# Performance work log

Hardware: AMD Instinct MI355X
Metric: run time of the kernel (lower is better)

Reference implementation:

```python
import math
import jax
import jax.numpy as jnp
from jax import lax

D_MODEL = 1024
BATCH = 8
SEQ = 8192
DEPTH = 2
DEC_BATCH = 16
DEC_SEQ = 16
PAST_LEN = 1024

CHUNK = 64
N_EVEN = (DEPTH + 1) // 2
N_ODD = DEPTH // 2
RMS_EPS = 1e-6
L2_EPS = 1e-6

S5_WIDTH = D_MODEL // 2
S5_GROUP = 16
S5_GROUPS = S5_WIDTH // S5_GROUP
S5_P = 64

GDN_DK = 128
GDN_DV = 128
GDN_HEADS = (D_MODEL - S5_WIDTH) // GDN_DV
GDN_QK = GDN_HEADS * GDN_DK
GDN_V = GDN_HEADS * GDN_DV
GDN_CONV = 4
GDN_CONV_CH = 2 * GDN_QK + GDN_V

OFF_QKV = S5_WIDTH
OFF_Z = OFF_QKV + GDN_CONV_CH
OFF_B = OFF_Z + GDN_V
OFF_A = OFF_B + GDN_HEADS
IN_COLS = OFF_A + GDN_HEADS
D_MIX_AB = S5_WIDTH + GDN_V

SWA_HEADS = 16
SWA_KV_HEADS = 4
SWA_GROUPS = SWA_HEADS // SWA_KV_HEADS
SWA_HEAD_DIM = 64
WINDOW = 128
WIN_CHUNKS = -(-WINDOW // CHUNK)
KV_WIN = min(WINDOW, PAST_LEN)

D_FF = -(-8 * D_MODEL // (3 * 256)) * 256


def rmsnorm(x, w):
    xf = x.astype(jnp.float32)
    y = xf * lax.rsqrt(jnp.mean(xf * xf, axis=-1, keepdims=True) + RMS_EPS)
    return (y * w.astype(jnp.float32)).astype(x.dtype)


def l2norm(x):
    return x * lax.rsqrt(jnp.sum(x * x, axis=-1, keepdims=True) + L2_EPS)


def swiglu(h, w_gate, w_up, w_down):
    return (jax.nn.silu(h @ w_gate) * (h @ w_up)) @ w_down


def s5_mixer(u, x0_re, x0_im, lam_re, lam_im, log_dt, b_re, b_im, c_re, c_im, d, w_glu, b_glu, chunk):
    f32 = jnp.float32
    bsz, L, _ = u.shape
    n = L // chunk
    uf = u.astype(f32).reshape(bsz, L, S5_GROUPS, S5_GROUP)
    lam = lax.complex(lam_re.astype(f32), lam_im.astype(f32))
    dt = jnp.exp(log_dt.astype(f32))[:, None]
    lam_bar = jnp.exp(lam * dt)
    b_bar = ((lam_bar - 1.0) / lam)[..., None] * lax.complex(b_re.astype(f32), b_im.astype(f32))
    c = lax.complex(c_re.astype(f32), c_im.astype(f32))
    a_blk = jnp.broadcast_to(lam_bar, (bsz, chunk, S5_GROUPS, S5_P))

    def combine(e1, e2):
        a1, b1 = e1
        a2, b2 = e2
        return a1 * a2, a2 * b1 + b2

    def step(carry, u_blk):
        bu = jnp.einsum('gpc,btgc->btgp', b_bar, u_blk.astype(jnp.complex64))
        bu = bu.at[:, 0].add(lam_bar * carry)
        _, xs = lax.associative_scan(combine, (a_blk, bu), axis=1)
        y_blk = jnp.einsum('gcp,btgp->btgc', c, xs).real
        return xs[:, -1], y_blk

    x0 = lax.complex(x0_re.astype(f32), x0_im.astype(f32))
    u_blocks = jnp.moveaxis(uf.reshape(bsz, n, chunk, S5_GROUPS, S5_GROUP), 1, 0)
    x_last, y = lax.scan(step, x0, u_blocks)
    y = jnp.moveaxis(y, 0, 1).reshape(bsz, L, S5_GROUPS, S5_GROUP)
    y = y + d.astype(f32).reshape(S5_GROUPS, S5_GROUP) * uf
    y = y.reshape(bsz, L, S5_WIDTH).astype(u.dtype)
    z = jax.nn.gelu(y)
    out = z * jax.nn.sigmoid(z @ w_glu + b_glu)
    return out, x_last.real, x_last.imag


def causal_conv(x, buf, w):
    L = x.shape[1]
    xp = jnp.concatenate([buf.astype(x.dtype), x], axis=1)
    y = xp[:, 0:L] * w[0]
    for j in range(1, GDN_CONV):
        y = y + xp[:, j:j + L] * w[j]
    return y, xp[:, -(GDN_CONV - 1):]


def gated_delta_chunked(q, k, v, g, beta, s0, chunk):
    bsz, L, H, _ = q.shape
    n = L // chunk

    def blk(t):
        t = t.reshape((bsz, n, chunk, H) + t.shape[3:])
        return jnp.moveaxis(t, 3, 1)

    q, k, v, g, beta = blk(q), blk(k), blk(v), blk(g), blk(beta)
    gc = jnp.cumsum(g, axis=-1)
    idx = jnp.arange(chunk)
    incl = idx[:, None] >= idx[None, :]
    strict = idx[:, None] > idx[None, :]
    decay = jnp.exp(jnp.where(incl, gc[..., :, None] - gc[..., None, :], -jnp.inf))
    kb = k * beta[..., None]
    a_mat = jnp.where(strict, jnp.einsum('bhnid,bhnjd->bhnij', kb, k) * decay, 0.0)
    eye = jnp.eye(chunk, dtype=q.dtype)
    t_inv = lax.linalg.triangular_solve(a_mat + eye, jnp.broadcast_to(eye, a_mat.shape),
                                        left_side=True, lower=True, unit_diagonal=True)
    gexp = jnp.exp(gc)[..., None]
    u_val = t_inv @ (v * beta[..., None])
    w_key = t_inv @ (kb * gexp)
    q_dec = q * gexp
    attn = jnp.einsum('bhnid,bhnjd->bhnij', q, k) * decay
    k_dec = k * jnp.exp(gc[..., -1:] - gc)[..., None]
    g_last = jnp.exp(gc[..., -1])

    def step(s, xs):
        u_c, w_c, q_c, a_c, k_c, gl = xs
        v_new = u_c - w_c @ s
        o = q_c @ s + a_c @ v_new
        s = s * gl[..., None, None] + jnp.swapaxes(k_c, -1, -2) @ v_new
        return s, o

    xs = tuple(jnp.moveaxis(t, 2, 0) for t in (u_val, w_key, q_dec, attn, k_dec, g_last))
    s_fin, o = lax.scan(step, s0, xs)
    o = jnp.moveaxis(jnp.moveaxis(o, 0, 2), 1, 3).reshape(bsz, L, H, -1)
    return o, s_fin


def gdn_mixer(qkv, z, b, a, conv_buf, s0, conv_w, a_log, dt_bias, norm_w, chunk):
    f32 = jnp.float32
    bsz, L, _ = qkv.shape
    y, new_buf = causal_conv(qkv, conv_buf, conv_w)
    y = jax.nn.silu(y).astype(f32)
    q = l2norm(y[..., :GDN_QK].reshape(bsz, L, GDN_HEADS, GDN_DK)) * (GDN_DK ** -0.5)
    k = l2norm(y[..., GDN_QK:2 * GDN_QK].reshape(bsz, L, GDN_HEADS, GDN_DK))
    v = y[..., 2 * GDN_QK:].reshape(bsz, L, GDN_HEADS, GDN_DV)
    beta = jax.nn.sigmoid(b.astype(f32))
    g = -jnp.exp(a_log.astype(f32)) * jax.nn.softplus(a.astype(f32) + dt_bias.astype(f32))
    o, s_fin = gated_delta_chunked(q, k, v, g, beta, s0.astype(f32), chunk)
    o = rmsnorm(o, norm_w) * jax.nn.silu(z.astype(f32).reshape(bsz, L, GDN_HEADS, GDN_DV))
    return o.reshape(bsz, L, GDN_V).astype(qkv.dtype), s_fin, new_buf


def mixer_ab(h, x0_re, x0_im, s0, conv_buf, w_in, lam_re, lam_im, log_dt, b_re, b_im, c_re, c_im,
             d, w_glu, b_glu, conv_w, a_log, dt_bias, norm_w, w_out, chunk):
    proj = h @ w_in
    a_out, x_re, x_im = s5_mixer(proj[..., :OFF_QKV], x0_re, x0_im, lam_re, lam_im, log_dt,
                                 b_re, b_im, c_re, c_im, d, w_glu, b_glu, chunk)
    b_out, s_fin, new_buf = gdn_mixer(proj[..., OFF_QKV:OFF_Z], proj[..., OFF_Z:OFF_B],
                                      proj[..., OFF_B:OFF_A], proj[..., OFF_A:IN_COLS],
                                      conv_buf, s0, conv_w, a_log, dt_bias, norm_w, chunk)
    out = jnp.concatenate([a_out, b_out], axis=-1) @ w_out
    return out, x_re, x_im, s_fin, new_buf


def sink_softmax(scores, sinks):
    sk = jnp.broadcast_to(sinks.astype(jnp.float32).reshape(SWA_KV_HEADS, SWA_GROUPS, 1, 1),
                          scores.shape[:-1] + (1,))
    return jax.nn.softmax(jnp.concatenate([scores, sk], axis=-1), axis=-1)[..., :-1]


def swa_prompt(h, wq, wk, wv, sinks, wo):
    bsz, L, _ = h.shape
    n = L // CHUNK
    span = (WIN_CHUNKS + 1) * CHUNK
    q = (h @ wq).reshape(bsz, n, CHUNK, SWA_KV_HEADS, SWA_GROUPS, SWA_HEAD_DIM)
    k = (h @ wk).reshape(bsz, L, SWA_KV_HEADS, SWA_HEAD_DIM)
    v = (h @ wv).reshape(bsz, L, SWA_KV_HEADS, SWA_HEAD_DIM)
    pad = ((0, 0), (WIN_CHUNKS, 0), (0, 0), (0, 0), (0, 0))
    kp = jnp.pad(k.reshape(bsz, n, CHUNK, SWA_KV_HEADS, SWA_HEAD_DIM), pad)
    vp = jnp.pad(v.reshape(bsz, n, CHUNK, SWA_KV_HEADS, SWA_HEAD_DIM), pad)
    kband = jnp.concatenate([kp[:, j:j + n] for j in range(WIN_CHUNKS + 1)], axis=2)
    vband = jnp.concatenate([vp[:, j:j + n] for j in range(WIN_CHUNKS + 1)], axis=2)
    key_chunk = jnp.arange(n)[:, None] - WIN_CHUNKS + jnp.arange(span)[None, :] // CHUNK
    valid = key_chunk >= 0
    scores = jnp.einsum('bnqkgd,bnskd->bnkgqs', q, kband).astype(jnp.float32) * (SWA_HEAD_DIM ** -0.5)
    scores = jnp.where(valid[None, :, None, None, None, :], scores, -1e30)
    p = sink_softmax(scores, sinks).astype(vband.dtype)
    o = jnp.einsum('bnkgqs,bnskd->bnqkgd', p, vband).reshape(bsz, L, SWA_HEADS * SWA_HEAD_DIM)
    return o @ wo, k[:, -KV_WIN:], v[:, -KV_WIN:]


def swa_sample(h, cache_k, cache_v, wq, wk, wv, sinks, wo):
    bsz, L, _ = h.shape
    q = (h @ wq).reshape(bsz, L, SWA_KV_HEADS, SWA_GROUPS, SWA_HEAD_DIM)
    k_new = (h @ wk).reshape(bsz, L, SWA_KV_HEADS, SWA_HEAD_DIM)
    v_new = (h @ wv).reshape(bsz, L, SWA_KV_HEADS, SWA_HEAD_DIM)
    k_all = jnp.concatenate([cache_k.astype(k_new.dtype), k_new], axis=1)
    v_all = jnp.concatenate([cache_v.astype(v_new.dtype), v_new], axis=1)
    scores = jnp.einsum('bqkgd,bskd->bkgqs', q, k_all).astype(jnp.float32) * (SWA_HEAD_DIM ** -0.5)
    p = sink_softmax(scores, sinks).astype(v_all.dtype)
    o = jnp.einsum('bkgqs,bskd->bqkgd', p, v_all).reshape(bsz, L, SWA_HEADS * SWA_HEAD_DIM)
    return o @ wo, k_all[:, -KV_WIN:], v_all[:, -KV_WIN:]


def trunk(x, s5_re, s5_im, gdn_s, gdn_conv, kv_k, kv_v, p, is_prompt):
    chunk = CHUNK if is_prompt else x.shape[1]
    n_re, n_im, n_s, n_conv, n_k, n_v = [], [], [], [], [], []
# ... rest of the reference not shown
```

## Files before the change

kernel.hip:

```cpp
#include <hip/hip_runtime.h>
#include <hip/hip_cooperative_groups.h>
#include <cstdio>
namespace cg = cooperative_groups;

#define LAS __attribute__((address_space(3)))
typedef unsigned short bf16_t;
typedef short bf16x8 __attribute__((ext_vector_type(8)));
typedef short bf16x4 __attribute__((ext_vector_type(4)));
typedef float f32x4 __attribute__((ext_vector_type(4)));
typedef unsigned u32x4 __attribute__((ext_vector_type(4)));
typedef unsigned u32x2 __attribute__((ext_vector_type(2)));

constexpr int TP = 65536;
constexpr int TS = 256;
constexpr int T = TP + TS;
constexpr int DM = 1024;
constexpr int NCH = 4160;
constexpr int CRG = 4352;
constexpr int CRV = 4112;

constexpr size_t al256(size_t x) { return (x + 255) & ~(size_t)255; }
constexpr size_t WS_W1T = 0;
constexpr size_t WS_WGLU = WS_W1T + (size_t)2816 * 1024 * 2;
constexpr size_t WS_WOUT = WS_WGLU + (size_t)512 * 512 * 2;
// ... 360 lines not shown
    __syncthreads();
}

__device__ __forceinline__ void phase0(KPR p, LAS unsigned char* lds) {
    const int tid = ltid(), G = gridDim.x, bx = blockIdx.x, lane = tid & 63, wid = tid >> 6;
    for (int g = bx; g < 32; g += G) s5_gen_group(p, g, lds);
    {
        const float* nf = p.in[9]; const float* nm = p.in[8];
        const int shift = (bx + G - (32 % G)) % G;
        for (int it = shift; it < 5840; it += G) {
            int t = it; WDesc d;
            if (t < 656) d = WDesc{p.in[11], 2568, 1024, 2568, 0, 0, (bf16_t*)(p.ws + WS_W1T), nullptr};
            else if ((t -= 656) < 64) d = WDesc{p.in[20], 512, 512, 512, 0, 0, (bf16_t*)(p.ws + WS_WGLU), nullptr};
            else if ((t -= 64) < 256) d = WDesc{p.in[26], 1024, 1024, 1024, 0, 0, (bf16_t*)(p.ws + WS_WOUT), nullptr};
            else if ((t -= 256) < 704) d = WDesc{p.in[32], 2816, 1024, 2816, 0, 1, (bf16_t*)(p.ws + WS_WF1_0), nf};
            else if ((t -= 704) < 704) d = WDesc{p.in[33], 2816, 1024, 2816, 128, 1, (bf16_t*)(p.ws + WS_WF1_0), nf};
            else if ((t -= 704) < 704) d = WDesc{p.in[34], 1024, 2816, 1024, 0, 0, (bf16_t*)(p.ws + WS_WFD_0), nullptr};
            else if ((t -= 704) < 256) d = WDesc{p.in[27], 1024, 1024, 1024, 0, 0, (bf16_t*)(p.ws + WS_WQKV), nm + 1024};
            else if ((t -= 256) < 64) d = WDesc{p.in[28], 256, 1024, 256, 1024, 0, (bf16_t*)(p.ws + WS_WQKV), nm + 1024};
            else if ((t -= 64) < 64) d = WDesc{p.in[29], 256, 1024, 256, 1280, 0, (bf16_t*)(p.ws + WS_WQKV), nm + 1024};
            else if ((t -= 64) < 256) d = WDesc{p.in[31], 1024, 1024, 1024, 0, 0, (bf16_t*)(p.ws + WS_WO), nullptr};
            else if ((t -= 256) < 704) d = WDesc{p.in[32] + (size_t)1024 * 2816, 2816, 1024, 2816, 0, 1, (bf16_t*)(p.ws + WS_WF1_1), nf + 1024};
            else if ((t -= 704) < 704) d = WDesc{p.in[33] + (size_t)1024 * 2816, 2816, 1024, 2816, 128, 1, (bf16_t*)(p.ws + WS_WF1_1), nf + 1024};
            else { t -= 704; d = WDesc{p.in[34] + (size_t)2816 * 1024, 1024, 2816, 1024, 0, 0, (bf16_t*)(p.ws + WS_WFD_1), nullptr}; }
            wt_tile(d, t, (LAS float*)lds);
        }
    }
    {
        bf16_t* h0 = (bf16_t*)(p.ws + WS_R1); const float* nw = p.in[8];
        f32x4 wv[4];
#pragma unroll
        for (int i = 0; i < 4; ++i) wv[i] = *(const f32x4*)(nw + lane * 4 + i * 256);
        for (int r = bx * 8 + wid; r < T; r += G * 8) {
            const float* xp = (r < TP) ? p.in[0] + (size_t)r * 1024 : p.in[1] + (size_t)(r - TP) * 1024;
            f32x4 v[4]; float s = 0.f;
#pragma unroll
            for (int i = 0; i < 4; ++i) { v[i] = *(const f32x4*)(xp + lane * 4 + i * 256); s += (v[i][0] * v[i][0] + v[i][1] * v[i][1]) + (v[i][2] * v[i][2] + v[i][3] * v[i][3]); }
#pragma unroll
            for (int o = 32; o >= 1; o >>= 1) s += __shfl_xor(s, o);
            const float rs = rsqrtf(s * (1.0f / 1024.0f) + 1e-6f);
#pragma unroll
            for (int i = 0; i < 4; ++i) { const f32x4 y = v[i] * rs * wv[i]; u32x2 w; w.x = cvt_pk_bf16(y[0], y[1]); w.y = cvt_pk_bf16(y[2], y[3]); *(u32x2*)(h0 + (size_t)r * 1024 + lane * 4 + i * 256) = w; }
        }
    }
    {
        const size_t gt = (size_t)bx * 512 + tid, gs = (size_t)G * 512;
        float* sq = (float*)(p.ws + WS_SUMSQ); for (size_t i = gt; i < (size_t)4 * T; i += gs) sq[i] = 0.f;
        unsigned* wpad = (unsigned*)(p.ws + WS_W1T + (size_t)2568 * 1024 * 2); for (size_t i = gt; i < (size_t)248 * 512; i += gs) wpad[i] = 0u;
        const float* ck = p.in[6]; const float* cv = p.in[7]; float* ok = p.out + O_SK; float* ov = p.out + O_SV;
        for (size_t i = gt; i < (size_t)16 * 112 * 256; i += gs) { const size_t b = i / (112 * 256), rem = i - b * (112 * 256); ok[b * 32768 + rem] = ck[b * 32768 + 4096 + rem]; ov[b * 32768 + rem] = cv[b * 32768 + 4096 + rem]; }
    }
}

__device__ __forceinline__ void gdn_prep_item(KPR p, int ch, LAS unsigned char* lds) {
    const int tid = ltid(), lane = tid & 63, w = tid >> 6, fr = lane & 15, fq = lane >> 4;
    const bool samp = ch >= 4096; int b, h, n; int rowbase;
    if (!samp) { b = ch >> 9; h = (ch >> 7) & 3; n = ch & 127; rowbase = b * 8192 + n * 64; } else { const int s = ch - 4096; b = s >> 2; h = s & 3; n = 0; rowbase = TP + b * 16; }
    const int ntok = samp ? 16 : 64;
    LAS bf16_t* qn = (LAS bf16_t*)lds; LAS bf16_t* kn = qn + 64 * 136; LAS bf16_t* vv = kn + 64 * 136;
    LAS float* Am = (LAS float*)(lds + 3 * 17408); LAS float* gcs = Am + 4096; LAS float* betas = gcs + 64; LAS float* egc = betas + 64;
    const bf16_t* qkvraw = (const bf16_t*)(p.ws + WS_R2); const float* gates = (const float*)(p.ws + WS_GATES);
    unsigned char* cb = p.ws + WS_R3 + (size_t)ch * GDN_CH_BYTES;
    bf16_t* o_uT = (bf16_t*)cb; bf16_t* o_w = (bf16_t*)(cb + 16384); bf16_t* o_qd = (bf16_t*)(cb + 32768); bf16_t* o_kdT = (bf16_t*)(cb + 49152); bf16_t* o_attn = (bf16_t*)(cb + 65536);
#ifndef NO_S1
    {
        const int tok = tid >> 3, seg = tid & 7; const float* cw = p.in[22]; const float* cst = p.in[5];
#pragma unroll
        for (int part = 0; part < 3; ++part) {
            const int cbase = part * 512 + h * 128 + seg * 16; float y[16];
#pragma unroll
            for (int i = 0; i < 16; ++i) y[i] = 0.f;
            if (tok < ntok) {
#pragma unroll
                for (int j = 0; j < 4; ++j) { const int ti = tok - 3 + j; const int tabs = n * 64 + ti; float xv[16];
                    if (tabs >= 0) { const u32x4 a0 = *(const u32x4*)(qkvraw + (size_t)(rowbase + ti) * 1536 + cbase), a1 = *(const u32x4*)(qkvraw + (size_t)(rowbase + ti) * 1536 + cbase + 8);
                        f32x4 t0, t1, t2, t3; unpack8(a0, t0, t1); unpack8(a1, t2, t3);
#pragma unroll
                        for (int i = 0; i < 4; ++i) { xv[i] = t0[i]; xv[4 + i] = t1[i]; xv[8 + i] = t2[i]; xv[12 + i] = t3[i]; } }
                    else if (samp) { const float* sp = cst + (size_t)(b * 3 + 3 + tabs) * 1536 + cbase;
#pragma unroll
                        for (int i = 0; i < 16; ++i) xv[i] = sp[i]; }
                    else {
#pragma unroll
                        for (int i = 0; i < 16; ++i) xv[i] = 0.f; }
#pragma unroll
                    for (int i = 0; i < 16; ++i) y[i] += xv[i] * cw[j * 1536 + cbase + i]; }
#pragma unroll
                for (int i = 0; i < 16; ++i) y[i] = silu_f(y[i]);
            }
            float sc = 1.0f;
            if (part < 2) { float ss = 0.f;
#pragma unroll
                for (int i = 0; i < 16; ++i) ss += y[i] * y[i];
                ss += __shfl_xor(ss, 1); ss += __shfl_xor(ss, 2); ss += __shfl_xor(ss, 4);
                sc = rsqrtf(ss + 1e-6f); if (part == 0) sc *= 0.08838834764831845f; }
            LAS bf16_t* dst = (part == 0 ? qn : (part == 1 ? kn : vv)) + tok * 136 + seg * 16;
            u32x4 w0, w1; w0.x = cvt_pk_bf16(y[0] * sc, y[1] * sc); w0.y = cvt_pk_bf16(y[2] * sc, y[3] * sc); w0.z = cvt_pk_bf16(y[4] * sc, y[5] * sc); w0.w = cvt_pk_bf16(y[6] * sc, y[7] * sc);
            w1.x = cvt_pk_bf16(y[8] * sc, y[9] * sc); w1.y = cvt_pk_bf16(y[10] * sc, y[11] * sc); w1.z = cvt_pk_bf16(y[12] * sc, y[13] * sc); w1.w = cvt_pk_bf16(y[14] * sc, y[15] * sc);
            *(LAS u32x4*)dst = w0; *(LAS u32x4*)(dst + 8) = w1;
        }
    }
#endif
    if (tid < 64) { float gg = 0.f, be = 0.f;
        if (tid < ntok) { const float a = gates[(size_t)(rowbase + tid) * 8 + 4 + h], bb = gates[(size_t)(rowbase + tid) * 8 + h];
            const float xs = a + p.in[24][h]; const float sp = xs > 20.f ? xs : log1pf(expf(xs)); gg = -expf(p.in[23][h]) * sp; be = 1.0f / (1.0f + expf(-bb)); }
        float gc = gg;
#pragma unroll
        for (int o = 1; o < 64; o <<= 1) { const float v = __shfl_up(gc, o); if (lane >= o) gc += v; }
        gcs[tid] = gc; betas[tid] = be; egc[tid] = expf(gc);
        if (tid == 63) ((float*)(p.ws + WS_GL))[ch] = expf(gc); }
    __syncthreads();
#ifndef NO_S3
    {
        const int rt = w & 3, kind = w >> 2; LAS bf16_t* am = kind ? qn : kn;
        bf16x8 af[4];
#pragma unroll
        for (int ks = 0; ks < 4; ++ks) af[ks] = *(const LAS bf16x8*)(am + (16 * rt + fr) * 136 + 32 * ks + 8 * fq);
#pragma unroll
        for (int ct = 0; ct < 4; ++ct) {
            f32x4 acc = (f32x4){0.f, 0.f, 0.f, 0.f};
            if (ct <= rt) {
#pragma unroll
                for (int ks = 0; ks < 4; ++ks) { const bf16x8 bfr = *(const LAS bf16x8*)(kn + (16 * ct + fr) * 136 + 32 * ks + 8 * fq); acc = __builtin_amdgcn_mfma_f32_16x16x32_bf16(af[ks], bfr, acc, 0, 0, 0); } }
            const int col = 16 * ct + fr; const float gcc = gcs[col];
#pragma unroll
            for (int j = 0; j < 4; ++j) { const int row = 16 * rt + 4 * fq + j; const float dec = __expf(fminf(gcs[row] - gcc, 0.f));
                if (kind == 0) Am[row * 64 + col] = (row > col) ? betas[row] * acc[j] * dec : 0.f;
                else o_attn[row * 64 + col] = f2bf((row >= col) ? acc[j] * dec : 0.f); }
        }
    }
#endif
    __syncthreads();
#ifndef NO_S4
    int vz = 0; asm volatile("" : "+v"(vz));
    if (tid < 256) {
        const int c = tid; const bool isu = c < 128; const int cc = isu ? c : c - 128; LAS bf16_t* srcm = isu ? vv : kn;
        LAS float* AmV = Am + vz; LAS float* beV = betas + vz; LAS float* egV = egc + vz;
        float X[64];
#pragma unroll
        for (int i = 0; i < 64; ++i) {
            float r = bf2f(srcm[i * 136 + cc]) * beV[i]; if (!isu) r *= egV[i];
            float pa[4] = {0.f, 0.f, 0.f, 0.f};
#pragma unroll
            for (int j4 = 0; j4 < (i + 3) / 4; ++j4) { const f32x4 a4 = *(const LAS f32x4*)(AmV + i * 64 + j4 * 4);
#pragma unroll
                for (int jj = 0; jj < 4; ++jj) { if (j4 * 4 + jj < i) pa[jj] += a4[jj] * X[j4 * 4 + jj]; } }
            r -= (pa[0] + pa[1]) + (pa[2] + pa[3]);
            asm volatile("" : "+v"(r) :: "memory"); X[i] = r; }
        if (isu) {
#pragma unroll
            for (int i8 = 0; i8 < 8; ++i8) { u32x4 wv; wv.x = cvt_pk_bf16(X[i8 * 8], X[i8 * 8 + 1]); wv.y = cvt_pk_bf16(X[i8 * 8 + 2], X[i8 * 8 + 3]); wv.z = cvt_pk_bf16(X[i8 * 8 + 4], X[i8 * 8 + 5]); wv.w = cvt_pk_bf16(X[i8 * 8 + 6], X[i8 * 8 + 7]);
                *(u32x4*)(o_uT + cc * 64 + i8 * 8) = wv; } }
        else {
#pragma unroll
            for (int i = 0; i < 64; ++i) o_w[i * 128 + cc] = f2bf(X[i]); }
    } else {
        const int c = tid - 256;
        LAS float* gcV = gcs + vz; LAS float* egV = egc + vz;
        if (c < 128) { const float gl_ = gcV[63];
#pragma unroll
            for (int i8 = 0; i8 < 8; ++i8) { float v[8];
#pragma unroll
                for (int e = 0; e < 8; ++e) { const int tk = i8 * 8 + e; v[e] = bf2f(kn[tk * 136 + c]) * __expf(gl_ - gcV[tk]); }
                u32x4 wv; wv.x = cvt_pk_bf16(v[0], v[1]); wv.y = cvt_pk_bf16(v[2], v[3]); wv.z = cvt_pk_bf16(v[4], v[5]); wv.w = cvt_pk_bf16(v[6], v[7]);
                *(u32x4*)(o_kdT + c * 64 + i8 * 8) = wv; } }
        else { const int cc = c - 128;
#pragma unroll 8
            for (int i = 0; i < 64; ++i) o_qd[i * 128 + cc] = f2bf(bf2f(qn[i * 136 + cc]) * egV[i]); }
    }
#endif
    __syncthreads();
}

struct GFrag { bf16x8 Aw[4], Aq[4], Aa[2], Ak[2]; bf16x4 u[2]; float gl; };
__device__ __forceinline__ void gdn_load(GFrag& f, const unsigned char* ws, int ch, int w, int sl, int fr, int fq) {
    const unsigned char* cb = ws + WS_R3 + (size_t)ch * GDN_CH_BYTES;
    const bf16_t* uT = (const bf16_t*)cb; const bf16_t* wm = (const bf16_t*)(cb + 16384); const bf16_t* qd = (const bf16_t*)(cb + 32768); const bf16_t* kdT = (const bf16_t*)(cb + 49152); const bf16_t* at = (const bf16_t*)(cb + 65536);
    if (w < 4) {
#pragma unroll
        for (int ks = 0; ks < 4; ++ks) { f.Aw[ks] = *(const bf16x8*)(wm + (16 * w + fr) * 128 + 32 * ks + 8 * fq); f.Aq[ks] = *(const bf16x8*)(qd + (16 * w + fr) * 128 + 32 * ks + 8 * fq); }
#pragma unroll
        for (int k2 = 0; k2 < 2; ++k2) f.Aa[k2] = *(const bf16x8*)(at + (16 * w + fr) * 64 + 32 * k2 + 8 * fq);
#pragma unroll
        for (int dt = 0; dt < 2; ++dt) f.u[dt] = *(const bf16x4*)(uT + (sl * 32 + 16 * dt + fr) * 64 + 16 * w + 4 * fq);
    }
#pragma unroll
    for (int k2 = 0; k2 < 2; ++k2) f.Ak[k2] = *(const bf16x8*)(kdT + (16 * w + fr) * 64 + 32 * k2 + 8 * fq);
    f.gl = ((const float*)(ws + WS_GL))[ch];
}
__device__ __forceinline__ void gdn_step(const GFrag& cur, f32x4 (&accS)[2], LAS unsigned char* ST, LAS unsigned char* VN, bf16_t* gorow, int ntok, int w, int fr, int fq) {
    f32x4 accO[2];
    if (w < 4) {
        f32x4 accV[2];
#pragma unroll
        for (int dt = 0; dt < 2; ++dt) { accV[dt] = (f32x4){0.f, 0.f, 0.f, 0.f}; accO[dt] = (f32x4){0.f, 0.f, 0.f, 0.f}; }
#pragma unroll
        for (int ks = 0; ks < 4; ++ks)
#pragma unroll
            for (int dt = 0; dt < 2; ++dt) { const bf16x8 bs = *(const LAS bf16x8*)(ST + (16 * dt + fr) * 272 + (32 * ks + 8 * fq) * 2);
                accV[dt] = __builtin_amdgcn_mfma_f32_16x16x32_bf16(cur.Aw[ks], bs, accV[dt], 0, 0, 0); accO[dt] = __builtin_amdgcn_mfma_f32_16x16x32_bf16(cur.Aq[ks], bs, accO[dt], 0, 0, 0); }
#pragma unroll
        for (int dt = 0; dt < 2; ++dt) { const float v0 = bf2f((bf16_t)cur.u[dt][0]) - accV[dt][0], v1 = bf2f((bf16_t)cur.u[dt][1]) - accV[dt][1], v2 = bf2f((bf16_t)cur.u[dt][2]) - accV[dt][2], v3 = bf2f((bf16_t)cur.u[dt][3]) - accV[dt][3];
            u32x2 wv; wv.x = cvt_pk_bf16(v0, v1); wv.y = cvt_pk_bf16(v2, v3); *(LAS u32x2*)(VN + (16 * dt + fr) * 144 + (16 * w + 4 * fq) * 2) = wv; }
    }
    LDS_BARRIER();
    if (w < 4) {
#pragma unroll
        for (int dt = 0; dt < 2; ++dt) {
#pragma unroll
            for (int k2 = 0; k2 < 2; ++k2) { const bf16x8 bv = *(const LAS bf16x8*)(VN + (16 * dt + fr) * 144 + (32 * k2 + 8 * fq) * 2); accO[dt] = __builtin_amdgcn_mfma_f32_16x16x32_bf16(cur.Aa[k2], bv, accO[dt], 0, 0, 0); }
#pragma unroll
            for (int j = 0; j < 4; ++j) { const int tok = 16 * w + 4 * fq + j; if (tok < ntok) gorow[(size_t)tok * 512 + 16 * dt] = f2bf(accO[dt][j]); } }
    }
#pragma unroll
    for (int d2 = 0; d2 < 2; ++d2) { accS[d2] = accS[d2] * cur.gl;
#pragma unroll
        for (int k2 = 0; k2 < 2; ++k2) { const bf16x8 bv = *(const LAS bf16x8*)(VN + (16 * d2 + fr) * 144 + (32 * k2 + 8 * fq) * 2); accS[d2] = __builtin_amdgcn_mfma_f32_16x16x32_bf16(cur.Ak[k2], bv, accS[d2], 0, 0, 0); }
        u32x2 wv; wv.x = cvt_pk_bf16(accS[d2][0], accS[d2][1]); wv.y = cvt_pk_bf16(accS[d2][2], accS[d2][3]);
        *(LAS u32x2*)(ST + (16 * d2 + fr) * 272 + (16 * w + 4 * fq) * 2) = wv; }
    LDS_BARRIER();
}
__device__ __forceinline__ void gdn_chain_item(KPR p, int item, LAS unsigned char* lds) {
    const int tid = ltid(), lane = tid & 63, w = __builtin_amdgcn_readfirstlane(tid >> 6), fr = lane & 15, fq = lane >> 4;
// ... 140 lines not shown
#pragma unroll
                for (int qt = 0; qt < 2; ++qt) oacc[dd][qt] = __builtin_amdgcn_mfma_f32_16x16x32_bf16(vf, pf[qt], oacc[dd][qt], 0, 0, 0); } }
    }
#pragma unroll
    for (int qt = 0; qt < 2; ++qt) { const int tok = 32 * th + 16 * qt + fr;
        if (tok < nq) {
#pragma unroll
            for (int dd = 0; dd < 4; ++dd) { u32x2 wv; wv.x = cvt_pk_bf16(oacc[dd][qt][0], oacc[dd][qt][1]); wv.y = cvt_pk_bf16(oacc[dd][qt][2], oacc[dd][qt][3]);
                *(u32x2*)(AO + (size_t)(qrow0 + tok) * 1024 + head * 64 + 16 * dd + 4 * fq) = wv; } } }
    __syncthreads();
}

__global__ void __launch_bounds__(512) fwd_kernel(Params p_arg) {
    extern __shared__ __attribute__((aligned(16))) unsigned char lds_raw[];
    LAS unsigned char* lds = (LAS unsigned char*)lds_raw;
    cg::grid_group grid = cg::this_grid();
    const int G = gridDim.x, bx = blockIdx.x, tid = threadIdx.x;
    const int lo = p_arg.ph_lo, hi = p_arg.ph_hi;
#ifndef PHMASK
#define PHMASK 0x7fff
#endif
#define IN(k) (((PHMASK >> (k)) & 1) && lo <= (k) && (k) < hi)
    unsigned* const barctr = (unsigned*)(p_arg.ws + WS_BAR); unsigned nbar = 0;
#define GRIDBAR() do { __syncthreads(); ++nbar; \
        if (tid == 0) { const unsigned target = nbar * (unsigned)G; __builtin_amdgcn_fence(__ATOMIC_RELEASE, "agent"); __hip_atomic_fetch_add(barctr, 1u, __ATOMIC_RELAXED, __HIP_MEMORY_SCOPE_AGENT); \
            while (__hip_atomic_load(barctr, __ATOMIC_RELAXED, __HIP_MEMORY_SCOPE_AGENT) < target) __builtin_amdgcn_s_sleep(1); \
            __builtin_amdgcn_fence(__ATOMIC_ACQUIRE, "agent"); } \
        __syncthreads(); } while (0)
#define SEAM(k) do { if (IN(k) && IN((k) + 1)) { if ((k) <= CG_SEAMS) grid.sync(); else GRIDBAR(); } } while (0)
#define PHASE_BEGIN(k) _Pragma("unroll 1") for (int rep_ = 0; rep_ < ((((REP_MASK) >> (k)) & 1) ? 2 : 1); ++rep_) { if (rep_) GRIDBAR();
#define PHASE_END }
#define R1 ((bf16_t*)(p.ws + WS_R1))
#define R2 ((bf16_t*)(p.ws + WS_R2))
#define ACT ((bf16_t*)(p.ws + WS_R3))
#define ZG ((bf16_t*)(p.ws + WS_R3 + GDN_BYTES))
#define XB ((bf16_t*)(p.ws + WS_R4))
#define GO XB
#define ZS5 (XB + (size_t)T * 512)
#define UCAT ((bf16_t*)(p.ws + WS_R5))
#define SUMSQ ((float*)(p.ws + WS_SUMSQ))
#define GATES ((float*)(p.ws + WS_GATES))
    PHASE_BEGIN(0)
    if (IN(0)) { KPR p = *launder_kp(); phase0(p, lds); }
    PHASE_END
    SEAM(0);
    PHASE_BEGIN(1)
    if (IN(1)) { KPR p = *launder_kp(); pg8::Gemm g{R1, (const bf16_t*)(p.ws + WS_W1T), 1024, 1024, 1024}; pg8::StaticOrder S; S.init(T, 2816, G, bx); Epi1 E{UCAT, R2, ZG, GATES}; pg8::gemm_phase(lds, g, S, E); }
    PHASE_END
    SEAM(1);
    PHASE_BEGIN(2)
    if (IN(2)) { KPR p = *launder_kp();
        { pg8::Gemm g{UCAT, (const bf16_t*)(p.ws + WS_HT), 384, 256, 256}; pg8::GroupOrder S{G, bx}; EpiS E{(float*)(p.ws + WS_R1)}; pg8::gemm_phase(lds, g, S, E); }
        __syncthreads();
        for (int ch = bx; ch < NCH; ch += G) gdn_prep_item(p, ch, lds);
        for (int i = bx * 512 + tid; i < 24 * 3 * 1536; i += G * 512) { const int c = i % 1536, j = (i / 1536) % 3, b = i / 4608;
            if (b < 8) p.out[O_PCONV + (size_t)(b * 3 + j) * 1536 + c] = bf2f(R2[(size_t)(b * 8192 + 8189 + j) * 1536 + c]);
            else p.out[O_SCONV + (size_t)((b - 8) * 3 + j) * 1536 + c] = bf2f(R2[(size_t)(TP + (b - 8) * 16 + 13 + j) * 1536 + c]); }
    }
    PHASE_END
    SEAM(2);
    PHASE_BEGIN(3)
    if (IN(3)) { KPR p = *launder_kp();
        for (int it = bx; it < 480; it += G) {
#ifdef REP_SUB
            if (rep_ == 1 && ((REP_SUB == 1) != (it < 128))) continue;
#endif
            if (it < 128) gdn_chain_item(p, it, lds);
            else if (it < 160) s5_scan_prompt(p, it - 128);
            else if (it < 416) gdn_chain_item(p, it - 160 + 128, lds);
            else s5_scan_sample(p, it - 416);
        }
    }
    PHASE_END
    SEAM(3);
    PHASE_BEGIN(4)
    if (IN(4)) { KPR p = *launder_kp();
        { pg8::Gemm g{UCAT, (const bf16_t*)(p.ws + WS_KGT), 384, 384, 384}; pg8::GroupOrder S{G, bx}; EpiY E{UCAT, p.in[19], ZS5}; pg8::gemm_phase(lds, g, S, E); }
        const float* nw = p.in[25];
        { const int l16 = tid & 15; const f32x4 w0 = *(const f32x4*)(nw + l16 * 8), w1 = *(const f32x4*)(nw + l16 * 8 + 4);
          const size_t gstride = ((size_t)G * 512) >> 4;
          for (size_t gi0 = ((size_t)bx * 512 + tid) >> 4; gi0 < (size_t)T * 4; gi0 += 4 * gstride) {
            u32x4 ow[4], zw[4];
#pragma unroll
            for (int q = 0; q < 4; ++q) { const size_t gi = gi0 + q * gstride; if (gi < (size_t)T * 4) { const size_t r = gi >> 2; const int h = (int)(gi & 3);
                ow[q] = *(const u32x4*)(GO + r * 512 + h * 128 + l16 * 8); zw[q] = *(const u32x4*)(ZG + r * 512 + h * 128 + l16 * 8); } else { ow[q] = (u32x4){0u, 0u, 0u, 0u}; zw[q] = ow[q]; } }
#pragma unroll
            for (int q = 0; q < 4; ++q) { const size_t gi = gi0 + q * gstride; const size_t r = gi >> 2; const int h = (int)(gi & 3);
                f32x4 o0, o1, z0, z1; unpack8(ow[q], o0, o1); unpack8(zw[q], z0, z1);
                float s = (o0[0] * o0[0] + o0[1] * o0[1]) + (o0[2] * o0[2] + o0[3] * o0[3]) + (o1[0] * o1[0] + o1[1] * o1[1]) + (o1[2] * o1[2] + o1[3] * o1[3]);
                s += __shfl_xor(s, 1); s += __shfl_xor(s, 2); s += __shfl_xor(s, 4); s += __shfl_xor(s, 8);
                const float rs = rsqrtf(s * (1.0f / 128.0f) + 1e-6f);
                f32x4 y0, y1;
#pragma unroll
                for (int j = 0; j < 4; ++j) { y0[j] = o0[j] * rs * w0[j] * silu_f(z0[j]); y1[j] = o1[j] * rs * w1[j] * silu_f(z1[j]); }
                if (gi < (size_t)T * 4) *(u32x4*)(R1 + r * 1024 + 512 + h * 128 + l16 * 8) = pack8(y0, y1); } } }
    }
    PHASE_END
    SEAM(4);
    PHASE_BEGIN(5)
    if (IN(5)) { KPR p = *launder_kp(); pg8::Gemm g{ZS5, (const bf16_t*)(p.ws + WS_WGLU), 512, 512, 512}; pg8::StaticOrder S; S.init(T, 512, G, bx); EpiGlu E{ZS5, p.in[21], R1}; pg8::gemm_phase(lds, g, S, E); }
    PHASE_END
    SEAM(5);
    PHASE_BEGIN(6)
    if (IN(6)) { KPR p = *launder_kp(); pg8::Gemm g{R1, (const bf16_t*)(p.ws + WS_WOUT), 1024, 1024, 1024}; pg8::StaticOrder S; S.init(T, 1024, G, bx); EpiRes E{p.in[0], p.in[1], XB, SUMSQ}; pg8::gemm_phase(lds, g, S, E); }
    PHASE_END
    SEAM(6);
    PHASE_BEGIN(7)
// ... 64 lines not shown
```

Measured before the change: 4.809 ms.

## Double-buffer GDN prep so the next chunk's conv overlaps the triangular solve

The per-chunk GDN prep loop becomes a software-pipelined phase with two LDS buffers. The upper 256 threads build the next chunk's depthwise conv, SiLU and L2-norm tiles into the spare buffer while the lower 256 threads run the serial WY triangular solve on the current chunk. The conv stage is also rewritten so each thread handles 4 channels over 8 tokens with a sliding register window, reusing loaded rows instead of re-reading each input 4 times. The cost is doubled LDS for the q/k/v tiles and more register pressure from the raw buffers.

```diff
diff --git a/kernel.hip b/kernel.hip
--- a/kernel.hip
+++ b/kernel.hip
@@ -436,123 +436,134 @@
     }
 }
 
-__device__ __forceinline__ void gdn_prep_item(KPR p, int ch, LAS unsigned char* lds) {
+struct GdnItem { int b, h, n, rowbase, ntok; bool samp; };
+__device__ __forceinline__ GdnItem gdn_decode(int ch) { GdnItem it; it.samp = ch >= 4096;
+    if (!it.samp) { it.b = ch >> 9; it.h = (ch >> 7) & 3; it.n = ch & 127; it.rowbase = it.b * 8192 + it.n * 64; it.ntok = 64; } else { const int s = ch - 4096; it.b = s >> 2; it.h = s & 3; it.n = 0; it.rowbase = TP + it.b * 16; it.ntok = 16; }
+    return it; }
+__device__ __forceinline__ void gdn_s1(KPR p, int ch, LAS unsigned char* buf, int t) {
+    const GdnItem it = gdn_decode(ch); const int h = it.h, b = it.b, n = it.n, rowbase = it.rowbase, ntok = it.ntok; const bool samp = it.samp;
+    LAS bf16_t* qn = (LAS bf16_t*)buf; LAS bf16_t* kn = qn + 64 * 136; LAS bf16_t* vv = kn + 64 * 136;
+    const bf16_t* qkvraw = (const bf16_t*)(p.ws + WS_R2); const float* cw = p.in[22]; const float* cst = p.in[5];
+    const int cg = t & 31, t0 = (t >> 5) * 8;
+    u32x2 raw[3][11];
+#pragma unroll
+    for (int part = 0; part < 3; ++part) { const int cbase = part * 512 + h * 128 + cg * 4;
+#pragma unroll
+        for (int jj = 0; jj < 11; ++jj) { const int ti = t0 - 3 + jj, tabs = n * 64 + ti; raw[part][jj] = (u32x2){0u, 0u};
+            if (ti < ntok) {
+                if (tabs >= 0) raw[part][jj] = *(const u32x2*)(qkvraw + (size_t)(rowbase + ti) * 1536 + cbase);
+                else if (samp) { const f32x4 f = *(const f32x4*)(cst + (size_t)(b * 3 + 3 + tabs) * 1536 + cbase); raw[part][jj].x = cvt_pk_bf16(f[0], f[1]); raw[part][jj].y = cvt_pk_bf16(f[2], f[3]); } } }
+    }
+#pragma unroll
+    for (int part = 0; part < 3; ++part) {
+        f32x4 xr[11]; f32x4 cwp[4];
+#pragma unroll
+        for (int j = 0; j < 4; ++j) cwp[j] = *(const f32x4*)(cw + j * 1536 + part * 512 + h * 128 + cg * 4);
+#pragma unroll
+        for (int jj = 0; jj < 11; ++jj) xr[jj] = (f32x4){bflo(raw[part][jj].x), bfhi(raw[part][jj].x), bflo(raw[part][jj].y), bfhi(raw[part][jj].y)};
+        LAS bf16_t* dstm = (part == 0 ? qn : (part == 1 ? kn : vv)) + cg * 4;
+        f32x4 y[8]; float ss[8];
+#pragma unroll
+        for (int tk = 0; tk < 8; ++tk) { const int tok = t0 + tk;
+            y[tk] = xr[tk] * cwp[0] + xr[tk + 1] * cwp[1] + xr[tk + 2] * cwp[2] + xr[tk + 3] * cwp[3];
+            if (tok >= ntok) y[tk] = (f32x4){0.f, 0.f, 0.f, 0.f};
+#pragma unroll
+            for (int e = 0; e < 4; ++e) y[tk][e] = silu_f(y[tk][e]);
+            ss[tk] = (y[tk][0] * y[tk][0] + y[tk][1] * y[tk][1]) + (y[tk][2] * y[tk][2] + y[tk][3] * y[tk][3]); }
+        if (part < 2) {
+#pragma unroll
+            for (int o = 1; o < 32; o <<= 1)
+#pragma unroll
+                for (int tk = 0; tk < 8; ++tk) ss[tk] += __shfl_xor(ss[tk], o); }
+#pragma unroll
+        for (int tk = 0; tk < 8; ++tk) { float sc = 1.0f;
+            if (part < 2) { sc = rsqrtf(ss[tk] + 1e-6f); if (part == 0) sc *= 0.08838834764831845f; }
+            u32x2 wv; wv.x = cvt_pk_bf16(y[tk][0] * sc, y[tk][1] * sc); wv.y = cvt_pk_bf16(y[tk][2] * sc, y[tk][3] * sc);
+            *(LAS u32x2*)(dstm + (t0 + tk) * 136) = wv; }
+    }
+}
+__device__ __forceinline__ void gdn_prep_phase(KPR p, LAS unsigned char* lds, int bx, int G) {
     const int tid = ltid(), lane = tid & 63, w = tid >> 6, fr = lane & 15, fq = lane >> 4;
-    const bool samp = ch >= 4096; int b, h, n; int rowbase;
-    if (!samp) { b = ch >> 9; h = (ch >> 7) & 3; n = ch & 127; rowbase = b * 8192 + n * 64; } else { const int s = ch - 4096; b = s >> 2; h = s & 3; n = 0; rowbase = TP + b * 16; }
-    const int ntok = samp ? 16 : 64;
-    LAS bf16_t* qn = (LAS bf16_t*)lds; LAS bf16_t* kn = qn + 64 * 136; LAS bf16_t* vv = kn + 64 * 136;
-    LAS float* Am = (LAS float*)(lds + 3 * 17408); LAS float* gcs = Am + 4096; LAS float* betas = gcs + 64; LAS float* egc = betas + 64;
-    const bf16_t* qkvraw = (const bf16_t*)(p.ws + WS_R2); const float* gates = (const float*)(p.ws + WS_GATES);
-    unsigned char* cb = p.ws + WS_R3 + (size_t)ch * GDN_CH_BYTES;
-    bf16_t* o_uT = (bf16_t*)cb; bf16_t* o_w = (bf16_t*)(cb + 16384); bf16_t* o_qd = (bf16_t*)(cb + 32768); bf16_t* o_kdT = (bf16_t*)(cb + 49152); bf16_t* o_attn = (bf16_t*)(cb + 65536);
-#ifndef NO_S1
-    {
-        const int tok = tid >> 3, seg = tid & 7; const float* cw = p.in[22]; const float* cst = p.in[5];
-#pragma unroll
-        for (int part = 0; part < 3; ++part) {
-            const int cbase = part * 512 + h * 128 + seg * 16; float y[16];
-#pragma unroll
-            for (int i = 0; i < 16; ++i) y[i] = 0.f;
-            if (tok < ntok) {
-#pragma unroll
-                for (int j = 0; j < 4; ++j) { const int ti = tok - 3 + j; const int tabs = n * 64 + ti; float xv[16];
-                    if (tabs >= 0) { const u32x4 a0 = *(const u32x4*)(qkvraw + (size_t)(rowbase + ti) * 1536 + cbase), a1 = *(const u32x4*)(qkvraw + (size_t)(rowbase + ti) * 1536 + cbase + 8);
-                        f32x4 t0, t1, t2, t3; unpack8(a0, t0, t1); unpack8(a1, t2, t3);
-#pragma unroll
-                        for (int i = 0; i < 4; ++i) { xv[i] = t0[i]; xv[4 + i] = t1[i]; xv[8 + i] = t2[i]; xv[12 + i] = t3[i]; } }
-                    else if (samp) { const float* sp = cst + (size_t)(b * 3 + 3 + tabs) * 1536 + cbase;
-#pragma unroll
-                        for (int i = 0; i < 16; ++i) xv[i] = sp[i]; }
-                    else {
-#pragma unroll
-                        for (int i = 0; i < 16; ++i) xv[i] = 0.f; }
-#pragma unroll
-                    for (int i = 0; i < 16; ++i) y[i] += xv[i] * cw[j * 1536 + cbase + i]; }
-#pragma unroll
-                for (int i = 0; i < 16; ++i) y[i] = silu_f(y[i]);
+    LAS float* Am = (LAS float*)(lds + 2 * 52224); LAS float* gcs = Am + 4096; LAS float* betas = gcs + 64; LAS float* egc = betas + 64;
+    const float* gates = (const float*)(p.ws + WS_GATES);
+    int ch = bx; if (ch >= NCH) return;
+    if (tid >= 256) gdn_s1(p, ch, lds, tid - 256);
+    for (int k = 0;; ++k) {
+        LAS unsigned char* cur = lds + (k & 1) * 52224; LAS unsigned char* nxt = lds + ((k + 1) & 1) * 52224;
+        LAS bf16_t* qn = (LAS bf16_t*)cur; LAS bf16_t* kn = qn + 64 * 136; LAS bf16_t* vv = kn + 64 * 136;
+        const GdnItem it = gdn_decode(ch); const int h = it.h, rowbase = it.rowbase, ntok = it.ntok;
+        unsigned char* cb = p.ws + WS_R3 + (size_t)ch * GDN_CH_BYTES;
+        bf16_t* o_uT = (bf16_t*)cb; bf16_t* o_w = (bf16_t*)(cb + 16384); bf16_t* o_qd = (bf16_t*)(cb + 32768); bf16_t* o_kdT = (bf16_t*)(cb + 49152); bf16_t* o_attn = (bf16_t*)(cb + 65536);
+        __syncthreads();
+        if (tid < 64) { float gg = 0.f, be = 0.f;
+            if (tid < ntok) { const float a = gates[(size_t)(rowbase + tid) * 8 + 4 + h], bb = gates[(size_t)(rowbase + tid) * 8 + h];
+                const float xs = a + p.in[24][h]; const float sp = xs > 20.f ? xs : log1pf(expf(xs)); gg = -expf(p.in[23][h]) * sp; be = 1.0f / (1.0f + expf(-bb)); }
+            float gc = gg;
+#pragma unroll
+            for (int o = 1; o < 64; o <<= 1) { const float v = __shfl_up(gc, o); if (lane >= o) gc += v; }
+            gcs[tid] = gc; betas[tid] = be; egc[tid] = expf(gc);
+            if (tid == 63) ((float*)(p.ws + WS_GL))[ch] = expf(gc); }
+        __syncthreads();
+        {
+            const int rt = w & 3, kind = w >> 2; LAS bf16_t* am = kind ? qn : kn;
+            bf16x8 af[4];
+#pragma unroll
+            for (int ks = 0; ks < 4; ++ks) af[ks] = *(const LAS bf16x8*)(am + (16 * rt + fr) * 136 + 32 * ks + 8 * fq);
+#pragma unroll
+            for (int ct = 0; ct < 4; ++ct) {
+                f32x4 acc = (f32x4){0.f, 0.f, 0.f, 0.f};
+                if (ct <= rt) {
+#pragma unroll
+                    for (int ks = 0; ks < 4; ++ks) { const bf16x8 bfr = *(const LAS bf16x8*)(kn + (16 * ct + fr) * 136 + 32 * ks + 8 * fq); acc = __builtin_amdgcn_mfma_f32_16x16x32_bf16(af[ks], bfr, acc, 0, 0, 0); } }
+                const int col = 16 * ct + fr; const float gcc = gcs[col];
+#pragma unroll
+                for (int j = 0; j < 4; ++j) { const int row = 16 * rt + 4 * fq + j; const float dec = __expf(fminf(gcs[row] - gcc, 0.f));
+                    if (kind == 0) Am[row * 64 + col] = (row > col) ? betas[row] * acc[j] * dec : 0.f;
+                    else o_attn[row * 64 + col] = f2bf((row >= col) ? acc[j] * dec : 0.f); }
             }
-            float sc = 1.0f;
-            if (part < 2) { float ss = 0.f;
-#pragma unroll
-                for (int i = 0; i < 16; ++i) ss += y[i] * y[i];
-                ss += __shfl_xor(ss, 1); ss += __shfl_xor(ss, 2); ss += __shfl_xor(ss, 4);
-                sc = rsqrtf(ss + 1e-6f); if (part == 0) sc *= 0.08838834764831845f; }
-            LAS bf16_t* dst = (part == 0 ? qn : (part == 1 ? kn : vv)) + tok * 136 + seg * 16;
-            u32x4 w0, w1; w0.x = cvt_pk_bf16(y[0] * sc, y[1] * sc); w0.y = cvt_pk_bf16(y[2] * sc, y[3] * sc); w0.z = cvt_pk_bf16(y[4] * sc, y[5] * sc); w0.w = cvt_pk_bf16(y[6] * sc, y[7] * sc);
-            w1.x = cvt_pk_bf16(y[8] * sc, y[9] * sc); w1.y = cvt_pk_bf16(y[10] * sc, y[11] * sc); w1.z = cvt_pk_bf16(y[12] * sc, y[13] * sc); w1.w = cvt_pk_bf16(y[14] * sc, y[15] * sc);
-            *(LAS u32x4*)dst = w0; *(LAS u32x4*)(dst + 8) = w1;
         }
-    }
-#endif
-    if (tid < 64) { float gg = 0.f, be = 0.f;
-        if (tid < ntok) { const float a = gates[(size_t)(rowbase + tid) * 8 + 4 + h], bb = gates[(size_t)(rowbase + tid) * 8 + h];
-            const float xs = a + p.in[24][h]; const float sp = xs > 20.f ? xs : log1pf(expf(xs)); gg = -expf(p.in[23][h]) * sp; be = 1.0f / (1.0f + expf(-bb)); }
-        float gc = gg;
-#pragma unroll
-        for (int o = 1; o < 64; o <<= 1) { const float v = __shfl_up(gc, o); if (lane >= o) gc += v; }
-        gcs[tid] = gc; betas[tid] = be; egc[tid] = expf(gc);
-        if (tid == 63) ((float*)(p.ws + WS_GL))[ch] = expf(gc); }
-    __syncthreads();
-#ifndef NO_S3
-    {
-        const int rt = w & 3, kind = w >> 2; LAS bf16_t* am = kind ? qn : kn;
-        bf16x8 af[4];
-#pragma unroll
-        for (int ks = 0; ks < 4; ++ks) af[ks] = *(const LAS bf16x8*)(am + (16 * rt + fr) * 136 + 32 * ks + 8 * fq);
-#pragma unroll
-        for (int ct = 0; ct < 4; ++ct) {
-            f32x4 acc = (f32x4){0.f, 0.f, 0.f, 0.f};
-            if (ct <= rt) {
-#pragma unroll
-                for (int ks = 0; ks < 4; ++ks) { const bf16x8 bfr = *(const LAS bf16x8*)(kn + (16 * ct + fr) * 136 + 32 * ks + 8 * fq); acc = __builtin_amdgcn_mfma_f32_16x16x32_bf16(af[ks], bfr, acc, 0, 0, 0); } }
-            const int col = 16 * ct + fr; const float gcc = gcs[col];
-#pragma unroll
-            for (int j = 0; j < 4; ++j) { const int row = 16 * rt + 4 * fq + j; const float dec = __expf(fminf(gcs[row] - gcc, 0.f));
-                if (kind == 0) Am[row * 64 + col] = (row > col) ? betas[row] * acc[j] * dec : 0.f;
-                else o_attn[row * 64 + col] = f2bf((row >= col) ? acc[j] * dec : 0.f); }
+        __syncthreads();
+        const int chn = ch + G;
+        int vz = 0; asm volatile("" : "+v"(vz));
+        if (tid < 256) {
+            const int c = tid; const bool isu = c < 128; const int cc = isu ? c : c - 128; LAS bf16_t* srcm = isu ? vv : kn;
+            LAS float* AmV = Am + vz; LAS float* beV = betas + vz; LAS float* egV = egc + vz;
+            float X[64];
+#pragma unroll
+            for (int i = 0; i < 64; ++i) {
+                float r = bf2f(srcm[i * 136 + cc]) * beV[i]; if (!isu) r *= egV[i];
+                float pa[4] = {0.f, 0.f, 0.f, 0.f};
+#pragma unroll
+                for (int j4 = 0; j4 < (i + 3) / 4; ++j4) { const f32x4 a4 = *(const LAS f32x4*)(AmV + i * 64 + j4 * 4);
+#pragma unroll
+                    for (int jj = 0; jj < 4; ++jj) { if (j4 * 4 + jj < i) pa[jj] += a4[jj] * X[j4 * 4 + jj]; } }
+                r -= (pa[0] + pa[1]) + (pa[2] + pa[3]);
+                asm volatile("" : "+v"(r) :: "memory"); X[i] = r; }
+            if (isu) {
+#pragma unroll
+                for (int i8 = 0; i8 < 8; ++i8) { u32x4 wv; wv.x = cvt_pk_bf16(X[i8 * 8], X[i8 * 8 + 1]); wv.y = cvt_pk_bf16(X[i8 * 8 + 2], X[i8 * 8 + 3]); wv.z = cvt_pk_bf16(X[i8 * 8 + 4], X[i8 * 8 + 5]); wv.w = cvt_pk_bf16(X[i8 * 8 + 6], X[i8 * 8 + 7]);
+                    *(u32x4*)(o_uT + cc * 64 + i8 * 8) = wv; } }
+            else {
+#pragma unroll
+                for (int i = 0; i < 64; ++i) o_w[i * 128 + cc] = f2bf(X[i]); }
+        } else {
+            const int c = tid - 256;
+            LAS float* gcV = gcs + vz; LAS float* egV = egc + vz;
+            if (c < 128) { const float gl_ = gcV[63];
+#pragma unroll
+                for (int i8 = 0; i8 < 8; ++i8) { float v[8];
+#pragma unroll
+                    for (int e = 0; e < 8; ++e) { const int tk = i8 * 8 + e; v[e] = bf2f(kn[tk * 136 + c]) * __expf(gl_ - gcV[tk]); }
+                    u32x4 wv; wv.x = cvt_pk_bf16(v[0], v[1]); wv.y = cvt_pk_bf16(v[2], v[3]); wv.z = cvt_pk_bf16(v[4], v[5]); wv.w = cvt_pk_bf16(v[6], v[7]);
+                    *(u32x4*)(o_kdT + c * 64 + i8 * 8) = wv; } }
+            else { const int cc = c - 128;
+#pragma unroll 8
+                for (int i = 0; i < 64; ++i) o_qd[i * 128 + cc] = f2bf(bf2f(qn[i * 136 + cc]) * egV[i]); }
+            if (chn < NCH) gdn_s1(p, chn, nxt, c);
         }
-    }
-#endif
-    __syncthreads();
-#ifndef NO_S4
-    int vz = 0; asm volatile("" : "+v"(vz));
-    if (tid < 256) {
-        const int c = tid; const bool isu = c < 128; const int cc = isu ? c : c - 128; LAS bf16_t* srcm = isu ? vv : kn;
-        LAS float* AmV = Am + vz; LAS float* beV = betas + vz; LAS float* egV = egc + vz;
-        float X[64];
-#pragma unroll
-        for (int i = 0; i < 64; ++i) {
-            float r = bf2f(srcm[i * 136 + cc]) * beV[i]; if (!isu) r *= egV[i];
-            float pa[4] = {0.f, 0.f, 0.f, 0.f};
-#pragma unroll
-            for (int j4 = 0; j4 < (i + 3) / 4; ++j4) { const f32x4 a4 = *(const LAS f32x4*)(AmV + i * 64 + j4 * 4);
-#pragma unroll
-                for (int jj = 0; jj < 4; ++jj) { if (j4 * 4 + jj < i) pa[jj] += a4[jj] * X[j4 * 4 + jj]; } }
-            r -= (pa[0] + pa[1]) + (pa[2] + pa[3]);
-            asm volatile("" : "+v"(r) :: "memory"); X[i] = r; }
-        if (isu) {
-#pragma unroll
-            for (int i8 = 0; i8 < 8; ++i8) { u32x4 wv; wv.x = cvt_pk_bf16(X[i8 * 8], X[i8 * 8 + 1]); wv.y = cvt_pk_bf16(X[i8 * 8 + 2], X[i8 * 8 + 3]); wv.z = cvt_pk_bf16(X[i8 * 8 + 4], X[i8 * 8 + 5]); wv.w = cvt_pk_bf16(X[i8 * 8 + 6], X[i8 * 8 + 7]);
-                *(u32x4*)(o_uT + cc * 64 + i8 * 8) = wv; } }
-        else {
-#pragma unroll
-            for (int i = 0; i < 64; ++i) o_w[i * 128 + cc] = f2bf(X[i]); }
-    } else {
-        const int c = tid - 256;
-        LAS float* gcV = gcs + vz; LAS float* egV = egc + vz;
-        if (c < 128) { const float gl_ = gcV[63];
-#pragma unroll
-            for (int i8 = 0; i8 < 8; ++i8) { float v[8];
-#pragma unroll
-                for (int e = 0; e < 8; ++e) { const int tk = i8 * 8 + e; v[e] = bf2f(kn[tk * 136 + c]) * __expf(gl_ - gcV[tk]); }
-                u32x4 wv; wv.x = cvt_pk_bf16(v[0], v[1]); wv.y = cvt_pk_bf16(v[2], v[3]); wv.z = cvt_pk_bf16(v[4], v[5]); wv.w = cvt_pk_bf16(v[6], v[7]);
-                *(u32x4*)(o_kdT + c * 64 + i8 * 8) = wv; } }
-        else { const int cc = c - 128;
-#pragma unroll 8
-            for (int i = 0; i < 64; ++i) o_qd[i * 128 + cc] = f2bf(bf2f(qn[i * 136 + cc]) * egV[i]); }
-    }
-#endif
+        if (chn >= NCH) break;
+        ch = chn;
+    }
     __syncthreads();
 }
 
@@ -799,7 +810,7 @@
     if (IN(2)) { KPR p = *launder_kp();
         { pg8::Gemm g{UCAT, (const bf16_t*)(p.ws + WS_HT), 384, 256, 256}; pg8::GroupOrder S{G, bx}; EpiS E{(float*)(p.ws + WS_R1)}; pg8::gemm_phase(lds, g, S, E); }
         __syncthreads();
-        for (int ch = bx; ch < NCH; ch += G) gdn_prep_item(p, ch, lds);
+        gdn_prep_phase(p, lds, bx, G);
         for (int i = bx * 512 + tid; i < 24 * 3 * 1536; i += G * 512) { const int c = i % 1536, j = (i / 1536) % 3, b = i / 4608;
             if (b < 8) p.out[O_PCONV + (size_t)(b * 3 + j) * 1536 + c] = bf2f(R2[(size_t)(b * 8192 + 8189 + j) * 1536 + c]);
             else p.out[O_SCONV + (size_t)((b - 8) * 3 + j) * 1536 + c] = bf2f(R2[(size_t)(TP + (b - 8) * 16 + 13 + j) * 1536 + c]); }
```

New measurement: 4.722 ms. About the same (-1.8%).
